# Performance work log

Measured on AMD Instinct MI355X. Metric: run time of the kernel, lower is better.

Reference implementation:

```python
"""Two layers of a hybrid decoder trunk with parallel head groups (Hymba-style).

Each layer:
  h = h + W_o concat[ A(xn), B(xn), C(xn) ],  xn = RMSNorm(h)
     A: chunked causal spatial-gating MLP (gMLP SGU, 128-position chunks, 4 heads x 128)
     B: short gated convolution  B * conv3(C * x)      (4 channel groups x 128)
     C: gated DeltaNet, short conv on q/k/v, per-head decay, chunked (8 heads x 128)
  h = h + W2 relu(W1 RMSNorm(h))^2                   (squared-ReLU MLP, 4*D)
  h = h + (p[i] W_pp) * sigmoid(RMSNorm(h) W_pg)     (per-layer input embedding)
final RMSNorm.

Inputs: x (BATCH, SEQ, D_MODEL), p (DEPTH, BATCH, SEQ, 256), per-layer weights stacked on a
leading DEPTH axis. Output: (BATCH, SEQ, D_MODEL).
"""
import math
import jax, jax.numpy as jnp
from jax import lax
import numpy as np

D_MODEL = 2048
BATCH = 4
SEQ = 4096
DEPTH = 2

PLE_DIM = 256
SG_HEADS = 4
SG_HEAD_DIM = 128
SG_WIDTH = SG_HEADS * SG_HEAD_DIM
SG_CHUNK = 128
SC_GROUPS = 4
SC_GROUP_DIM = 128
SC_WIDTH = SC_GROUPS * SC_GROUP_DIM
SC_KERNEL = 3
GDN_HEADS = 8
GDN_HEAD_DIM = 128
GDN_WIDTH = GDN_HEADS * GDN_HEAD_DIM
GDN_CONV = 4
GDN_CHUNK = 64

MIX_WIDTH = SG_WIDTH + SC_WIDTH + GDN_WIDTH
D_FF = 4 * D_MODEL
EPS = 1e-6

IN_SIZES = (2 * SG_WIDTH, 3 * SC_WIDTH, 3 * GDN_WIDTH, GDN_WIDTH, GDN_HEADS, GDN_HEADS)
IN_COLS = int(sum(IN_SIZES))
IN_SPLITS = [int(s) for s in np.cumsum(IN_SIZES)[:-1]]


def rmsnorm(x, g):
    x32 = x.astype(jnp.float32)
    y = x32 * lax.rsqrt(jnp.mean(x32 * x32, axis=-1, keepdims=True) + EPS)
    return (y * g).astype(x.dtype)


def group_rmsnorm(x, g, n_groups):
    shp = x.shape
    xg = x.reshape(shp[:-1] + (n_groups, shp[-1] // n_groups))
    y = rmsnorm(xg, g.reshape(n_groups, shp[-1] // n_groups))
    return y.reshape(shp)


def layernorm(x, g, b):
    x32 = x.astype(jnp.float32)
    mu = jnp.mean(x32, axis=-1, keepdims=True)
    var = jnp.mean(jnp.square(x32 - mu), axis=-1, keepdims=True)
    return ((x32 - mu) * lax.rsqrt(var + EPS) * g + b).astype(x.dtype)


def causal_dwconv(x, w):
    K = w.shape[0]
    S = x.shape[1]
    xp = jnp.pad(x, ((0, 0), (K - 1, 0), (0, 0)))
    y = xp[:, 0:S] * w[0]
    for j in range(1, K):
        y = y + xp[:, j:j + S] * w[j]
    return y


def spatial_gating(u, v, ln_g, ln_b, w_s, b_s):
    Bsz, S, _ = v.shape
    nc = S // SG_CHUNK
    vh = v.reshape(Bsz, nc, SG_CHUNK, SG_HEADS, SG_HEAD_DIM)
    vh = layernorm(vh, ln_g.reshape(SG_HEADS, SG_HEAD_DIM), ln_b.reshape(SG_HEADS, SG_HEAD_DIM))
    w_causal = jnp.tril(w_s)
    f = jnp.einsum('hts,bnshd->bnthd', w_causal, vh) + jnp.transpose(b_s)[None, None, :, :, None]
    return u * f.reshape(Bsz, S, SG_WIDTH)


def gated_delta_chunked(q, k, v, g, beta):
    """Gated delta rule S_t = a_t S_{t-1} (I - b_t k_t k_t^T) + b_t k_t v_t^T, o_t = S_t^T q_t.
    q, k: (B, S, H, Dk) l2-normalised; v: (B, S, H, Dv); g: (B, S, H) log decay; beta: (B, S, H).
    Computed in float32 with WY chunks of GDN_CHUNK. Returns (B, S, H, Dv)."""
    Bsz, S, H, Dk = q.shape
    Dv = v.shape[-1]
    L = GDN_CHUNK
    nc = S // L

    def chunk4(t):
        return t.reshape(Bsz, nc, L, H, t.shape[-1]).transpose(0, 3, 1, 2, 4)

    def chunk3(t):
        return t.reshape(Bsz, nc, L, H).transpose(0, 3, 1, 2)

    q = chunk4(q.astype(jnp.float32)) * (Dk ** -0.5)
    k = chunk4(k.astype(jnp.float32))
    v = chunk4(v.astype(jnp.float32))
    gc = jnp.cumsum(chunk3(g.astype(jnp.float32)), axis=-1)
    beta = chunk3(beta.astype(jnp.float32))

    incl = jnp.tril(jnp.ones((L, L), dtype=bool))
    strict = jnp.tril(jnp.ones((L, L), dtype=bool), -1)
    diff = gc[..., :, None] - gc[..., None, :]
    decay_incl = jnp.where(incl, jnp.exp(jnp.where(incl, diff, 0.0)), 0.0)
    decay_strict = jnp.where(strict, decay_incl, 0.0)

    kb = k * beta[..., None]
    vb = v * beta[..., None]
    A = jnp.einsum('bhnid,bhnjd->bhnij', kb, k) * decay_strict
    eye = jnp.eye(L, dtype=jnp.float32)
    rhs = jnp.concatenate([vb, kb * jnp.exp(gc)[..., None]], axis=-1)
    sol = lax.linalg.triangular_solve(A + eye, rhs, left_side=True, lower=True,
                                      transpose_a=False, conjugate_a=False, unit_diagonal=True)
    value, kcd = sol[..., :Dv], sol[..., Dv:]

    intra = jnp.einsum('bhnid,bhnjd->bhnij', q, k) * decay_incl
    q_exp = q * jnp.exp(gc)[..., None]
    k_tail = k * jnp.exp(gc[..., -1:] - gc)[..., None]
    g_last = jnp.exp(gc[..., -1])

    def step(state, inp):
        qe, kc, val, intra_c, kt, gl = inp
        v_new = val - jnp.einsum('bhld,bhdv->bhlv', kc, state)
        o = jnp.einsum('bhld,bhdv->bhlv', qe, state) + jnp.einsum('bhij,bhjv->bhiv', intra_c, v_new)
        state = state * gl[..., None, None] + jnp.einsum('bhld,bhlv->bhdv', kt, v_new)
        return state, o

    xs = (jnp.moveaxis(q_exp, 2, 0), jnp.moveaxis(kcd, 2, 0), jnp.moveaxis(value, 2, 0),
          jnp.moveaxis(intra, 2, 0), jnp.moveaxis(k_tail, 2, 0), jnp.moveaxis(g_last, 2, 0))
    s0 = jnp.zeros((Bsz, H, Dk, Dv), jnp.float32)
    _, o = lax.scan(step, s0, xs)
    return o.transpose(1, 0, 3, 2, 4).reshape(Bsz, S, H, Dv)


def l2norm(x):
    x32 = x.astype(jnp.float32)
    return x32 * lax.rsqrt(jnp.sum(x32 * x32, axis=-1, keepdims=True) + EPS)


def hybrid_layer(h, p_i, norm_mix, w_in, sg_ln_g, sg_ln_b, sg_w, sg_b, sc_conv, gdn_conv,
                 gdn_a_log, gdn_dt_bias, gdn_norm, out_norm_a, out_norm_b, w_o, norm_ffn,
                 w_ff1, w_ff2, norm_ple, w_ple_gate, w_ple_proj):
    Bsz, S, _ = h.shape
    xn = rmsnorm(h, norm_mix)
    proj = xn @ w_in
    sg_uv, sc_bcx, gdn_qkv, gdn_z, gdn_a, gdn_b = jnp.split(proj, IN_SPLITS, axis=-1)

    u, v = jnp.split(jax.nn.gelu(sg_uv), 2, axis=-1)
    ya = spatial_gating(u, v, sg_ln_g, sg_ln_b, sg_w, sg_b)
    ya = group_rmsnorm(ya, out_norm_a, SG_HEADS)

    gb, gc_, xin = jnp.split(sc_bcx, 3, axis=-1)
    yb = gb * causal_dwconv(gc_ * xin, sc_conv)
    yb = group_rmsnorm(yb, out_norm_b, SC_GROUPS)

    qkv = jax.nn.silu(causal_dwconv(gdn_qkv, gdn_conv))
    q, k, vv = jnp.split(qkv, 3, axis=-1)
    q = l2norm(q.reshape(Bsz, S, GDN_HEADS, GDN_HEAD_DIM))
    k = l2norm(k.reshape(Bsz, S, GDN_HEADS, GDN_HEAD_DIM))
    vv = vv.reshape(Bsz, S, GDN_HEADS, GDN_HEAD_DIM)
    g = -jnp.exp(gdn_a_log.astype(jnp.float32)) * jax.nn.softplus(
        gdn_a.astype(jnp.float32) + gdn_dt_bias.astype(jnp.float32))
    beta = jax.nn.sigmoid(gdn_b.astype(jnp.float32))
    o = gated_delta_chunked(q, k, vv, g, beta)
    z = gdn_z.reshape(Bsz, S, GDN_HEADS, GDN_HEAD_DIM).astype(jnp.float32)
    yc = (rmsnorm(o, gdn_norm) * jax.nn.silu(z)).reshape(Bsz, S, GDN_WIDTH).astype(h.dtype)

    h = h + jnp.concatenate([ya, yb, yc], axis=-1) @ w_o

    hn = rmsnorm(h, norm_ffn)
    h = h + jnp.square(jax.nn.relu(hn @ w_ff1)) @ w_ff2

    hn = rmsnorm(h, norm_ple)
    h = h + (p_i @ w_ple_proj) * jax.nn.sigmoid(hn @ w_ple_gate)
    return h


def setup_inputs(seed: int = 0) -> dict:
    key = jax.random.key(seed)
    ks = jax.random.split(key, 24)

    def nrm(k, shape, scale):
        return jax.random.normal(k, shape, jnp.float32) * scale

    def gain(k, w):
        return 1.0 + nrm(k, (DEPTH, w), 0.02)

    dt = jnp.exp(jax.random.uniform(ks[11], (DEPTH, GDN_HEADS), jnp.float32,
                                    math.log(1e-3), math.log(1e-1)))
    return {
        "x": nrm(ks[0], (BATCH, SEQ, D_MODEL), 1.0),
        "p": nrm(ks[1], (DEPTH, BATCH, SEQ, PLE_DIM), 1.0),
        "norm_mix": gain(ks[2], D_MODEL),
        "w_in": nrm(ks[3], (DEPTH, D_MODEL, IN_COLS), D_MODEL ** -0.5),
        "sg_ln_g": gain(ks[4], SG_WIDTH),
        "sg_ln_b": nrm(ks[5], (DEPTH, SG_WIDTH), 0.02),
        "sg_w": nrm(ks[6], (DEPTH, SG_HEADS, SG_CHUNK, SG_CHUNK), 0.5 * SG_CHUNK ** -0.5),
        "sg_b": 1.0 + nrm(ks[7], (DEPTH, SG_HEADS, SG_CHUNK), 0.1),
        "sc_conv": nrm(ks[8], (DEPTH, SC_KERNEL, SC_WIDTH), SC_KERNEL ** -0.5),
        "gdn_conv": nrm(ks[9], (DEPTH, GDN_CONV, 3 * GDN_WIDTH), GDN_CONV ** -0.5),
        "gdn_a_log": jnp.log(jax.random.uniform(ks[10], (DEPTH, GDN_HEADS), jnp.float32, 1.0, 16.0)),
        "gdn_dt_bias": dt + jnp.log(-jnp.expm1(-dt)),
        "gdn_norm": gain(ks[12], GDN_HEAD_DIM),
        "out_norm_a": gain(ks[13], SG_WIDTH),
        "out_norm_b": gain(ks[14], SC_WIDTH),
        "w_o": nrm(ks[15], (DEPTH, MIX_WIDTH, D_MODEL), MIX_WIDTH ** -0.5),
        "norm_ffn": gain(ks[16], D_MODEL),
        "w_ff1": nrm(ks[17], (DEPTH, D_MODEL, D_FF), D_MODEL ** -0.5),
        "w_ff2": nrm(ks[18], (DEPTH, D_FF, D_MODEL), D_FF ** -0.5),
        "norm_ple": gain(ks[19], D_MODEL),
        "w_ple_gate": nrm(ks[20], (DEPTH, D_MODEL, D_MODEL), D_MODEL ** -0.5),
        "w_ple_proj": nrm(ks[21], (DEPTH, PLE_DIM, D_MODEL), PLE_DIM ** -0.5),
        "norm_final": 1.0 + nrm(ks[22], (D_MODEL,), 0.02),
    }


def reference(x, p, norm_mix, w_in, sg_ln_g, sg_ln_b, sg_w, sg_b, sc_conv, gdn_conv,
              gdn_a_log, gdn_dt_bias, gdn_norm, out_norm_a, out_norm_b, w_o, norm_ffn,
              w_ff1, w_ff2, norm_ple, w_ple_gate, w_ple_proj, norm_final):
    h = x
    for i in range(DEPTH):
        h = hybrid_layer(h, p[i], norm_mix[i], w_in[i], sg_ln_g[i], sg_ln_b[i], sg_w[i], sg_b[i],
                         sc_conv[i], gdn_conv[i], gdn_a_log[i], gdn_dt_bias[i], gdn_norm[i],
                         out_norm_a[i], out_norm_b[i], w_o[i], norm_ffn[i], w_ff1[i], w_ff2[i],
                         norm_ple[i], w_ple_gate[i], w_ple_proj[i])
    return rmsnorm(h, norm_final)
```

## Files before the change

kernel.hip:

```cpp
#include <hip/hip_runtime.h>
#include <hip/hip_cooperative_groups.h>
#include <cstdio>
#include <cstdint>
#include <cstddef>
namespace cg = cooperative_groups;

#ifndef MK_COOP
#define MK_COOP 1
#endif

#define LAS __attribute__((address_space(3)))
typedef unsigned short bf16_t;
typedef short bf16x8 __attribute__((ext_vector_type(8)));
typedef float f32x4 __attribute__((ext_vector_type(4)));
typedef float f32x2 __attribute__((ext_vector_type(2)));
typedef unsigned u32x4 __attribute__((ext_vector_type(4)));
typedef unsigned u32x2 __attribute__((ext_vector_type(2)));

namespace pg8 {
constexpr int BM = 256, BK = 64, HALF = 128, HTB = HALF * BK * 2, STAGE_BYTES = 8 * HTB, NXCD = 8, WGM = 8;
__host__ __device__ __forceinline__ int lds_byte(int r, int c) { const int st = (r >> 4) * 2 + (c >> 5), rr = r & 15, cc = c & 31, ob = rr * 64 + cc * 2; return st * 1024 + (ob ^ (((ob >> 9) & 1) << 5)); }
__host__ __device__ __forceinline__ void stage_rc(int b, int& R, int& C) { const int st = b / 1024, sb = b % 1024, swz = sb ^ (((sb >> 9) & 1) << 5); R = (st >> 1) * 16 + swz / 64; C = (st & 1) * 32 + (swz % 64) / 2; }
__host__ __device__ __forceinline__ int perm32(int rho) { const int n = rho >> 4, i = rho & 15; return 8 * (i >> 2) + 4 * n + (i & 3); }

// ... 267 lines not shown
    LAS bf16_t* Qb = (LAS bf16_t*)(L + 17408);
    LAS float* Af = (LAS float*)(L + 34816);
    LAS float* X = (LAS float*)(L + 51200);
    LAS float* gcs = (LAS float*)(L + 116736);
    LAS float* bts = gcs + 64;
    LAS float* egc = gcs + 128;
    unsigned char* gbase = GDN + (size_t)item * GDN_ITEM;
    bf16_t* g_qexp = (bf16_t*)gbase; bf16_t* g_kcd = (bf16_t*)(gbase + 16384); bf16_t* g_ktT = (bf16_t*)(gbase + 32768);
    bf16_t* g_valT = (bf16_t*)(gbase + 49152); bf16_t* g_intra = (bf16_t*)(gbase + 65536);

    if (wave == 0) {
        const float a = AB[(size_t)(tok0 + lane) * 16 + h], bb = AB[(size_t)(tok0 + lane) * 16 + 8 + h];
        const float xs = a + dt_bias[h];
        const float sp = xs > 20.f ? xs : log1pf(__expf(xs));
        float c = -__expf(a_log[h]) * sp;
#pragma unroll
        for (int o = 1; o < 64; o <<= 1) { const float t = __shfl_up(c, o); if (lane >= o) c += t; }
        gcs[lane] = c; bts[lane] = sigmoidf_(bb); egc[lane] = __expf(c);
    }
    __syncthreads();
    if (wave < 6) {
        const int cgi = tid % 48, seg = tid / 48, which = cgi >> 4, cc = (cgi & 15) * 8;
        const int col = C_Q + which * 1024 + h * 128 + cc;
        float w[4][8];
#pragma unroll
        for (int j = 0; j < 4; ++j) { const f32x4 a = *(const f32x4*)(convw + j * 3072 + which * 1024 + h * 128 + cc), bq = *(const f32x4*)(convw + j * 3072 + which * 1024 + h * 128 + cc + 4);
            w[j][0] = a[0]; w[j][1] = a[1]; w[j][2] = a[2]; w[j][3] = a[3]; w[j][4] = bq[0]; w[j][5] = bq[1]; w[j][6] = bq[2]; w[j][7] = bq[3]; }
        float x0[8], x1[8], x2[8], x3[8];
        auto ldrow = [&](int r, float (&dst)[8]) {
            if (n * 64 + r >= 0) { const u32x4 v = *(const u32x4*)(P + (size_t)(tok0 + r) * PJ + col);
                dst[0] = bflo(v.x); dst[1] = bfhi(v.x); dst[2] = bflo(v.y); dst[3] = bfhi(v.y); dst[4] = bflo(v.z); dst[5] = bfhi(v.z); dst[6] = bflo(v.w); dst[7] = bfhi(v.w); }
            else {
#pragma unroll
                for (int e = 0; e < 8; ++e) dst[e] = 0.f; }
        };
        ldrow(seg * 8 - 3, x0); ldrow(seg * 8 - 2, x1); ldrow(seg * 8 - 1, x2);
#pragma unroll
        for (int i = 0; i < 8; ++i) {
            const int t = seg * 8 + i;
            ldrow(t, x3);
            float y[8]; float ss = 0.f;
#pragma unroll
            for (int e = 0; e < 8; ++e) { const float c = w[0][e] * x0[e] + w[1][e] * x1[e] + w[2][e] * x2[e] + w[3][e] * x3[e]; y[e] = c * sigmoidf_(c); ss += y[e] * y[e]; }
            ss += __shfl_xor(ss, 1); ss += __shfl_xor(ss, 2); ss += __shfl_xor(ss, 4); ss += __shfl_xor(ss, 8);
            const float rn = 1.0f / sqrtf(ss + EPSF);
            const float bt = bts[t], eg = egc[t];
            if (which == 0) {
                const float s = rn * 0.08838834764831845f;
                u32x4 o; o.x = pk2(y[0] * s, y[1] * s); o.y = pk2(y[2] * s, y[3] * s); o.z = pk2(y[4] * s, y[5] * s); o.w = pk2(y[6] * s, y[7] * s);
                *(LAS u32x4*)(Qb + t * 136 + cc) = o;
            } else if (which == 1) {
                u32x4 o; o.x = pk2(y[0] * rn, y[1] * rn); o.y = pk2(y[2] * rn, y[3] * rn); o.z = pk2(y[4] * rn, y[5] * rn); o.w = pk2(y[6] * rn, y[7] * rn);
                *(LAS u32x4*)(Kb + t * 136 + cc) = o;
                const float s = rn * bt * eg;
                *(LAS f32x4*)(X + t * 256 + 128 + cc) = (f32x4){y[0] * s, y[1] * s, y[2] * s, y[3] * s};
                *(LAS f32x4*)(X + t * 256 + 128 + cc + 4) = (f32x4){y[4] * s, y[5] * s, y[6] * s, y[7] * s};
            } else {
                *(LAS f32x4*)(X + t * 256 + cc) = (f32x4){y[0] * bt, y[1] * bt, y[2] * bt, y[3] * bt};
                *(LAS f32x4*)(X + t * 256 + cc + 4) = (f32x4){y[4] * bt, y[5] * bt, y[6] * bt, y[7] * bt};
            }
#pragma unroll
            for (int e = 0; e < 8; ++e) { x0[e] = x1[e]; x1[e] = x2[e]; x2[e] = x3[e]; }
        }
    }
    __syncthreads();
    {
        const int ti = wave >> 1;
        bf16x8 ak[4], aq[4];
#pragma unroll
        for (int kb = 0; kb < 4; ++kb) { ak[kb] = *(const LAS bf16x8*)(Kb + (16 * ti + c15) * 136 + 32 * kb + 8 * q4); aq[kb] = *(const LAS bf16x8*)(Qb + (16 * ti + c15) * 136 + 32 * kb + 8 * q4); }
#pragma unroll
        for (int jj = 0; jj < 2; ++jj) {
            const int tj = 2 * (wave & 1) + jj;
            f32x4 dk = (f32x4){0.f, 0.f, 0.f, 0.f}, dq = (f32x4){0.f, 0.f, 0.f, 0.f};
#pragma unroll
            for (int kb = 0; kb < 4; ++kb) { const bf16x8 bk = *(const LAS bf16x8*)(Kb + (16 * tj + c15) * 136 + 32 * kb + 8 * q4);
                dk = __builtin_amdgcn_mfma_f32_16x16x32_bf16(ak[kb], bk, dk, 0, 0, 0); dq = __builtin_amdgcn_mfma_f32_16x16x32_bf16(aq[kb], bk, dq, 0, 0, 0); }
            const int j = 16 * tj + c15; const float gj = gcs[j];
#pragma unroll
            for (int r = 0; r < 4; ++r) { const int i = 16 * ti + 4 * q4 + r;
                const float dec = (j <= i) ? __expf(fminf(gcs[i] - gj, 0.f)) : 0.f;
                Af[i * 64 + j] = (j < i) ? bts[i] * dk[r] * dec : 0.f;
                g_intra[i * 64 + kperm(j)] = (bf16_t)(pk2(dq[r] * dec, 0.f) & 0xffffu); }
        }
    }
    __syncthreads();
    if (tid < 256) {
        const int c = tid;
        float x[64];
#pragma unroll
        for (int i = 0; i < 64; ++i) {
            float a = X[i * 256 + c];
#pragma unroll
            for (int j = 0; j < i; ++j) a -= Af[i * 64 + j] * x[j];
            x[i] = a;
        }
        if (c < 128) {
#pragma unroll
            for (int k = 0; k < 8; ++k) { u32x4 o; o.x = pk2(x[8 * k], x[8 * k + 1]); o.y = pk2(x[8 * k + 2], x[8 * k + 3]); o.z = pk2(x[8 * k + 4], x[8 * k + 5]); o.w = pk2(x[8 * k + 6], x[8 * k + 7]);
                *(u32x4*)(g_valT + c * 64 + 8 * k) = o; }
        } else {
            const int pd = kperm(c - 128);
#pragma unroll
            for (int i = 0; i < 64; ++i) g_kcd[i * 128 + pd] = (bf16_t)(pk2(x[i], 0.f) & 0xffffu);
        }
    } else {
        const int t2 = tid - 256;
        {
            const int l = t2 >> 2, kb = t2 & 3; const float eg = egc[l];
#pragma unroll
            for (int k4 = 0; k4 < 4; ++k4) { float v[8];
#pragma unroll
                for (int e = 0; e < 8; ++e) { const int pos = 8 * k4 + e, qq = pos >> 3, jh = (pos >> 2) & 1, r = pos & 3; v[e] = bf2f(Qb[l * 136 + 32 * kb + 16 * jh + 4 * qq + r]) * eg; }
                u32x4 o; o.x = pk2(v[0], v[1]); o.y = pk2(v[2], v[3]); o.z = pk2(v[4], v[5]); o.w = pk2(v[6], v[7]);
                *(u32x4*)(g_qexp + l * 128 + 32 * kb + 8 * k4) = o; }
        }
        {
            const int d = t2 >> 1, kb2 = t2 & 1; const float glast = gcs[63];
#pragma unroll
            for (int k4 = 0; k4 < 4; ++k4) { float v[8];
#pragma unroll
                for (int e = 0; e < 8; ++e) { const int pos = 8 * k4 + e, qq = pos >> 3, jh = (pos >> 2) & 1, r = pos & 3; const int l = 32 * kb2 + 16 * jh + 4 * qq + r; v[e] = bf2f(Kb[l * 136 + d]) * __expf(glast - gcs[l]); }
                u32x4 o; o.x = pk2(v[0], v[1]); o.y = pk2(v[2], v[3]); o.z = pk2(v[4], v[5]); o.w = pk2(v[6], v[7]);
                *(u32x4*)(g_ktT + d * 64 + 32 * kb2 + 8 * k4) = o; }
        }
        if (t2 == 0) GL[item] = egc[63];
    }
    __syncthreads();
}

__device__ __forceinline__ void gdn_scan(LAS unsigned char* L, int bh, const unsigned char* GDN, const float* GL, const bf16_t* P, const float* gnorm, bf16_t* MIX, int tid) {
    const int h = bh & 7, b = bh >> 3;
    const int wave = tid >> 6, lane = tid & 63, q4 = lane >> 4, c15 = lane & 15;
    LAS unsigned char* Lq = L;
    LAS unsigned char* Lk = L + 17408;
    LAS unsigned char* Lt = L + 34816;
    LAS unsigned char* Li = L + 53248;
    LAS float* Lo = (LAS float*)(L + 62464);
    f32x4 S[8];
#pragma unroll
    for (int T = 0; T < 8; ++T) S[T] = (f32x4){0.f, 0.f, 0.f, 0.f};
    u32x4 pf[7];
    const int c0 = tid, c1 = tid + 512;
#define SCAN_LOAD(nn) do { const unsigned char* gb_ = GDN + (size_t)(bh * 64 + (nn)) * GDN_ITEM; \
        pf[0] = *(const u32x4*)(gb_ + c0 * 16); pf[1] = *(const u32x4*)(gb_ + c1 * 16); \
        pf[2] = *(const u32x4*)(gb_ + 16384 + c0 * 16); pf[3] = *(const u32x4*)(gb_ + 16384 + c1 * 16); \
        pf[4] = *(const u32x4*)(gb_ + 32768 + c0 * 16); pf[5] = *(const u32x4*)(gb_ + 32768 + c1 * 16); \
        pf[6] = *(const u32x4*)(gb_ + 65536 + c0 * 16); } while (0)
#define SCAN_STORE() do { \
        *(LAS u32x4*)(Lq + (c0 >> 4) * 272 + (c0 & 15) * 16) = pf[0]; *(LAS u32x4*)(Lq + (c1 >> 4) * 272 + (c1 & 15) * 16) = pf[1]; \
        *(LAS u32x4*)(Lk + (c0 >> 4) * 272 + (c0 & 15) * 16) = pf[2]; *(LAS u32x4*)(Lk + (c1 >> 4) * 272 + (c1 & 15) * 16) = pf[3]; \
        *(LAS u32x4*)(Lt + (c0 >> 3) * 144 + (c0 & 7) * 16) = pf[4]; *(LAS u32x4*)(Lt + (c1 >> 3) * 144 + (c1 & 7) * 16) = pf[5]; \
        *(LAS u32x4*)(Li + (c0 >> 3) * 144 + (c0 & 7) * 16) = pf[6]; } while (0)
    SCAN_LOAD(0); SCAN_STORE();
    __syncthreads();
    for (int n = 0; n < 64; ++n) {
        if (n + 1 < 64) SCAN_LOAD(n + 1);
        const unsigned char* gb = GDN + (size_t)(bh * 64 + n) * GDN_ITEM;
        const float gl = GL[bh * 64 + n];
        u32x2 vraw[4];
#pragma unroll
        for (int t = 0; t < 4; ++t) vraw[t] = *(const u32x2*)(gb + 49152 + ((16 * wave + c15) * 64 + 16 * t + 4 * q4) * 2);
        bf16x8 Sp[4];
#pragma unroll
        for (int kb = 0; kb < 4; ++kb) Sp[kb] = pack8(S[2 * kb], S[2 * kb + 1]);
        f32x4 Vn[4];
#pragma unroll
        for (int t = 0; t < 4; ++t) {
            f32x4 pa = (f32x4){0.f, 0.f, 0.f, 0.f};
#pragma unroll
            for (int kb = 0; kb < 4; ++kb) { const bf16x8 a = *(const LAS bf16x8*)(Lk + (16 * t + c15) * 272 + (32 * kb + 8 * q4) * 2); pa = __builtin_amdgcn_mfma_f32_16x16x32_bf16(a, Sp[kb], pa, 0, 0, 0); }
            Vn[t] = (f32x4){bflo(vraw[t].x), bfhi(vraw[t].x), bflo(vraw[t].y), bfhi(vraw[t].y)} - pa;
        }
        bf16x8 Vp[2];
        Vp[0] = pack8(Vn[0], Vn[1]); Vp[1] = pack8(Vn[2], Vn[3]);
#pragma unroll
        for (int t = 0; t < 4; ++t) {
            f32x4 o = (f32x4){0.f, 0.f, 0.f, 0.f};
#pragma unroll
            for (int kb = 0; kb < 4; ++kb) { const bf16x8 a = *(const LAS bf16x8*)(Lq + (16 * t + c15) * 272 + (32 * kb + 8 * q4) * 2); o = __builtin_amdgcn_mfma_f32_16x16x32_bf16(a, Sp[kb], o, 0, 0, 0); }
#pragma unroll
            for (int kb = 0; kb < 2; ++kb) { const bf16x8 a = *(const LAS bf16x8*)(Li + (16 * t + c15) * 144 + (32 * kb + 8 * q4) * 2); o = __builtin_amdgcn_mfma_f32_16x16x32_bf16(a, Vp[kb], o, 0, 0, 0); }
#pragma unroll
            for (int r = 0; r < 4; ++r) Lo[(16 * t + 4 * q4 + r) * 132 + 16 * wave + c15] = o[r];
        }
#pragma unroll
        for (int T = 0; T < 8; ++T) {
            f32x4 s = S[T] * gl;
#pragma unroll
            for (int kb = 0; kb < 2; ++kb) { const bf16x8 a = *(const LAS bf16x8*)(Lt + (16 * T + c15) * 144 + (32 * kb + 8 * q4) * 2); s = __builtin_amdgcn_mfma_f32_16x16x32_bf16(a, Vp[kb], s, 0, 0, 0); }
            S[T] = s;
        }
        __syncthreads();
        {
            const int l = tid >> 3, part = tid & 7; const size_t tok = (size_t)b * SEQL + n * 64 + l;
            f32x4 ov[4]; float ss = 0.f;
#pragma unroll
            for (int k = 0; k < 4; ++k) { ov[k] = *(const LAS f32x4*)(Lo + l * 132 + part * 16 + 4 * k); ss += (ov[k][0] * ov[k][0] + ov[k][1] * ov[k][1]) + (ov[k][2] * ov[k][2] + ov[k][3] * ov[k][3]); }
            ss += __shfl_xor(ss, 1); ss += __shfl_xor(ss, 2); ss += __shfl_xor(ss, 4);
            const float rstd = 1.0f / sqrtf(ss * (1.0f / 128.f) + EPSF);
            const u32x4 z0 = *(const u32x4*)(P + tok * PJ + C_Z + h * 128 + part * 16), z1 = *(const u32x4*)(P + tok * PJ + C_Z + h * 128 + part * 16 + 8);
            float zz[16] = {bflo(z0.x), bfhi(z0.x), bflo(z0.y), bfhi(z0.y), bflo(z0.z), bfhi(z0.z), bflo(z0.w), bfhi(z0.w), bflo(z1.x), bfhi(z1.x), bflo(z1.y), bfhi(z1.y), bflo(z1.z), bfhi(z1.z), bflo(z1.w), bfhi(z1.w)};
            float res[16];
#pragma unroll
            for (int k = 0; k < 4; ++k) { const f32x4 gg = *(const f32x4*)(gnorm + part * 16 + 4 * k);
#pragma unroll
                for (int e = 0; e < 4; ++e) { const float z = zz[4 * k + e]; res[4 * k + e] = ov[k][e] * rstd * gg[e] * (z * sigmoidf_(z)); } }
            u32x4 w0, w1; w0.x = pk2(res[0], res[1]); w0.y = pk2(res[2], res[3]); w0.z = pk2(res[4], res[5]); w0.w = pk2(res[6], res[7]);
            w1.x = pk2(res[8], res[9]); w1.y = pk2(res[10], res[11]); w1.z = pk2(res[12], res[13]); w1.w = pk2(res[14], res[15]);
            *(u32x4*)(MIX + tok * DM + 1024 + h * 128 + part * 16) = w0; *(u32x4*)(MIX + tok * DM + 1024 + h * 128 + part * 16 + 8) = w1;
        }
        if (n + 1 < 64) SCAN_STORE();
        __syncthreads();
    }
#undef SCAN_LOAD
#undef SCAN_STORE
}

__device__ __forceinline__ void sgu_item(LAS unsigned char* L, int item, const bf16_t* P, const float* sgw, const float* sgb, const float* lng, const float* lnb, const float* ona, bf16_t* MIX, int tid) {
    const int h = item & 3, n = (item >> 2) & 31, b = item >> 7;
    const size_t tok0 = (size_t)b * SEQL + n * 128;
    const int wave = tid >> 6, lane = tid & 63, q4 = lane >> 4, c15 = lane & 15;
    LAS bf16_t* Wl = (LAS bf16_t*)L;
    LAS bf16_t* Vt = (LAS bf16_t*)(L + 34816);
    {
        const int t = tid >> 2, s0 = (tid & 3) * 32; const float* wr = sgw + (size_t)h * 16384 + t * 128 + s0;
#pragma unroll
        for (int k = 0; k < 4; ++k) { const f32x4 a = *(const f32x4*)(wr + 8 * k), c = *(const f32x4*)(wr + 8 * k + 4); float v[8] = {a[0], a[1], a[2], a[3], c[0], c[1], c[2], c[3]};
#pragma unroll
            for (int e = 0; e < 8; ++e) v[e] = (s0 + 8 * k + e <= t) ? v[e] : 0.f;
            u32x4 o; o.x = pk2(v[0], v[1]); o.y = pk2(v[2], v[3]); o.z = pk2(v[4], v[5]); o.w = pk2(v[6], v[7]);
            *(LAS u32x4*)(Wl + t * 136 + s0 + 8 * k) = o; }
    }
    {
        const int s = tid >> 2, d0 = (tid & 3) * 32; const bf16_t* vr = P + (tok0 + s) * PJ + C_V + h * 128 + d0;
        float v[32]; float sm = 0.f;
#pragma unroll
        for (int k = 0; k < 4; ++k) { const u32x4 w = *(const u32x4*)(vr + 8 * k); v[8 * k] = bflo(w.x); v[8 * k + 1] = bfhi(w.x); v[8 * k + 2] = bflo(w.y); v[8 * k + 3] = bfhi(w.y); v[8 * k + 4] = bflo(w.z); v[8 * k + 5] = bfhi(w.z); v[8 * k + 6] = bflo(w.w); v[8 * k + 7] = bfhi(w.w); }
#pragma unroll
        for (int e = 0; e < 32; ++e) sm += v[e];
        sm += __shfl_xor(sm, 1); sm += __shfl_xor(sm, 2);
        const float mu = sm * (1.0f / 128.f); float sq = 0.f;
#pragma unroll
        for (int e = 0; e < 32; ++e) { v[e] -= mu; sq += v[e] * v[e]; }
        sq += __shfl_xor(sq, 1); sq += __shfl_xor(sq, 2);
        const float rstd = 1.0f / sqrtf(sq * (1.0f / 128.f) + EPSF);
#pragma unroll
        for (int e = 0; e < 32; ++e) { const float y = v[e] * rstd * lng[h * 128 + d0 + e] + lnb[h * 128 + d0 + e]; Vt[(d0 + e) * 136 + s] = (bf16_t)(pk2(y, 0.f) & 0xffffu); }
    }
    __syncthreads();
    {
        f32x4 D[8];
#pragma unroll
        for (int tj = 0; tj < 8; ++tj) D[tj] = (f32x4){0.f, 0.f, 0.f, 0.f};
        const int nkb = (wave >> 1) + 1;
        for (int kb = 0; kb < nkb; ++kb) {
            const bf16x8 a = *(const LAS bf16x8*)(Wl + (16 * wave + c15) * 136 + 32 * kb + 8 * q4);
#pragma unroll
            for (int tj = 0; tj < 8; ++tj) { const bf16x8 bv = *(const LAS bf16x8*)(Vt + (16 * tj + c15) * 136 + 32 * kb + 8 * q4); D[tj] = __builtin_amdgcn_mfma_f32_16x16x32_bf16(a, bv, D[tj], 0, 0, 0); }
        }
        float ss[4] = {0.f, 0.f, 0.f, 0.f};
#pragma unroll
        for (int r = 0; r < 4; ++r) { const int t = 16 * wave + 4 * q4 + r; const float bias = sgb[h * 128 + t]; const bf16_t* ur = P + (tok0 + t) * PJ + C_U + h * 128 + c15;
#pragma unroll
            for (int tj = 0; tj < 8; ++tj) { const float uu = bf2f(ur[16 * tj]); const float y = uu * (D[tj][r] + bias); D[tj][r] = y; ss[r] += y * y; } }
#pragma unroll
        for (int r = 0; r < 4; ++r) { float s = ss[r]; s += __shfl_xor(s, 1); s += __shfl_xor(s, 2); s += __shfl_xor(s, 4); s += __shfl_xor(s, 8); ss[r] = 1.0f / sqrtf(s * (1.0f / 128.f) + EPSF); }
#pragma unroll
        for (int r = 0; r < 4; ++r) { const int t = 16 * wave + 4 * q4 + r; bf16_t* orow = MIX + (tok0 + t) * DM + h * 128 + c15;
#pragma unroll
            for (int tj = 0; tj < 8; ++tj) orow[16 * tj] = (bf16_t)(pk2(D[tj][r] * ss[r] * ona[h * 128 + 16 * tj + c15], 0.f) & 0xffffu); }
    }
    __syncthreads();
}

__device__ __forceinline__ void unpack8(const u32x4 w, float (&v)[8]) { v[0] = bflo(w.x); v[1] = bfhi(w.x); v[2] = bflo(w.y); v[3] = bfhi(w.y); v[4] = bflo(w.z); v[5] = bfhi(w.z); v[6] = bflo(w.w); v[7] = bfhi(w.w); }
__device__ __forceinline__ void shortconv_token(int tok, const bf16_t* P, const float* scw, const float* onb, bf16_t* MIX, int lane) {
    const int c = lane * 8, pos = tok & (SEQL - 1);
    const bf16_t* row = P + (size_t)tok * PJ;
    float gb[8], acc[8];
    unpack8(*(const u32x4*)(row + C_GB + c), gb);
#pragma unroll
    for (int e = 0; e < 8; ++e) acc[e] = 0.f;
#pragma unroll
    for (int j = 0; j < 3; ++j) {
        const int back = 2 - j;
        if (pos - back >= 0) { float g[8], xi[8]; const bf16_t* r2 = row - (size_t)back * PJ;
            unpack8(*(const u32x4*)(r2 + C_GC + c), g); unpack8(*(const u32x4*)(r2 + C_XI + c), xi);
            const f32x4 w0 = *(const f32x4*)(scw + j * 512 + c), w1 = *(const f32x4*)(scw + j * 512 + c + 4);
#pragma unroll
            for (int e = 0; e < 4; ++e) { acc[e] += w0[e] * (g[e] * xi[e]); acc[4 + e] += w1[e] * (g[4 + e] * xi[4 + e]); } }
    }
    float ss = 0.f;
#pragma unroll
    for (int e = 0; e < 8; ++e) { acc[e] *= gb[e]; ss += acc[e] * acc[e]; }
    ss += __shfl_xor(ss, 1); ss += __shfl_xor(ss, 2); ss += __shfl_xor(ss, 4); ss += __shfl_xor(ss, 8);
    const float rstd = 1.0f / sqrtf(ss * (1.0f / 128.f) + EPSF);
    const f32x4 g0 = *(const f32x4*)(onb + c), g1 = *(const f32x4*)(onb + c + 4);
    u32x4 o; o.x = pk2(acc[0] * rstd * g0[0], acc[1] * rstd * g0[1]); o.y = pk2(acc[2] * rstd * g0[2], acc[3] * rstd * g0[3]);
    o.z = pk2(acc[4] * rstd * g1[0], acc[5] * rstd * g1[1]); o.w = pk2(acc[6] * rstd * g1[2], acc[7] * rstd * g1[3]);
    *(u32x4*)(MIX + (size_t)tok * DM + 512 + c) = o;
}

typedef const char __attribute__((address_space(4))) kchar_t;
#define KARG(field) (*(decltype(Args::field) const __attribute__((address_space(4)))*)(kp + offsetof(Args, field)))
#define PHASE_BEGIN int tid = threadIdx.x; asm volatile("" : "+v"(tid)); const int lane = tid & 63, wave = __builtin_amdgcn_readfirstlane(tid >> 6); \
    const int G = gridDim.x, bx = blockIdx.x, gw = bx * NWAVES + wave, NGW = G * NWAVES; (void)lane; (void)gw; (void)NGW; \
    kchar_t* kp = (kchar_t*)__builtin_amdgcn_kernarg_segment_ptr(); asm volatile("" : "+s"(kp)); \
    unsigned char* ws = KARG(ws); (void)ws; int l = lsel; asm volatile("" : "+s"(l));
#define WSP(T, off) ((T*)(ws + (off)))
__global__ void __launch_bounds__(NTHREADS, 2) hybrid_fwd(Args a) {
    extern __shared__ __attribute__((aligned(16))) unsigned char lds_raw[];
    LAS unsigned char* L = (LAS unsigned char*)lds_raw;
    const int lo = a.ph_lo, hi = a.ph_hi, coop = a.coop;
#ifndef PH_MASK
#define PH_MASK 0xFFFFu
#endif
#define IN(k) (((PH_MASK >> ((k) >= 20 ? 10 : (k) % 10)) & 1u) && lo <= (k) && (k) < hi)
#define SEAM() do { if (coop) cg::this_grid().sync(); else __syncthreads(); } while (0)

#pragma unroll 1
    for (int lsel = 0; lsel < 2; ++lsel) {
        const int pb = lsel * 10;
        if (IN(pb + 0)) {
            PHASE_BEGIN
            LAS float* scr = (LAS float*)(L + wave * 16384);
            constexpr int I_IN = 32 * (INP / 32), I_O = 32 * 64, I_1 = 32 * 256, I_2 = 128 * 64, I_G = 32 * 64, I_P = 4 * 64;
            constexpr int NITEMS = I_IN + I_O + I_1 + I_2 + I_G + I_P;
            for (int it = gw; it < NITEMS; it += NGW) {
                int r = it;
                if (r < I_IN) { transpose_item(KARG(w_in) + (size_t)l * DM * INC, DM, INC, INP, WSP(bf16_t, WS_WIN), scr, r, lane); continue; } r -= I_IN;
                if (r < I_O) { transpose_item(KARG(w_o) + (size_t)l * DM * DM, DM, DM, DM, WSP(bf16_t, WS_WO), scr, r, lane); continue; } r -= I_O;
                if (r < I_1) { transpose_item(KARG(w_ff1) + (size_t)l * DM * FFD, DM, FFD, FFD, WSP(bf16_t, WS_W1), scr, r, lane); continue; } r -= I_1;
                if (r < I_2) { transpose_item(KARG(w_ff2) + (size_t)l * DM * FFD, FFD, DM, DM, WSP(bf16_t, WS_W2), scr, r, lane); continue; } r -= I_2;
                if (r < I_G) { transpose_item(KARG(w_ple_gate) + (size_t)l * DM * DM, DM, DM, DM, WSP(bf16_t, WS_WG), scr, r, lane); continue; } r -= I_G;
                transpose_item(KARG(w_ple_proj) + (size_t)l * PLE * DM, PLE, DM, DM, WSP(bf16_t, WS_WP), scr, r, lane);
            }
            {
                const f32x4* src = (const f32x4*)(KARG(p) + (size_t)l * TOK * PLE); u32x2* dst = WSP(u32x2, WS_P16);
                for (int i = bx * NTHREADS + tid; i < TOK * PLE / 4; i += G * NTHREADS) { const f32x4 v = src[i]; u32x2 w; w.x = pk2(v[0], v[1]); w.y = pk2(v[2], v[3]); dst[i] = w; }
            }
            const float* hsrc = (l == 0) ? KARG(x) : (const float*)KARG(out);
            for (int m = gw; m < TOK; m += NGW) rms_row_bf16(hsrc + (size_t)m * DM, KARG(norm_mix) + l * DM, WSP(bf16_t, WS_XN) + (size_t)m * DM, lane);
        }
        if (IN(pb + 0) && IN(pb + 1)) SEAM();
        if (IN(pb + 1)) {
            PHASE_BEGIN
            pg8::Gemm g{WSP(bf16_t, WS_XN), WSP(bf16_t, WS_WIN), TOK, INP, DM}; pg8::StaticOrder S; S.init(TOK, INP, G, bx);
            EpiProj E{WSP(bf16_t, WS_BIG), WSP(float, WS_AB)};
            pg8::gemm_phase<EpiProj>(L, g, S, E, tid);
        }
        if (IN(pb + 1) && IN(pb + 2)) SEAM();
        if (IN(pb + 2)) {
            PHASE_BEGIN
            for (int it = bx; it < 2048; it += G)
                gdn_chunk_item(L, it, WSP(bf16_t, WS_BIG), WSP(float, WS_AB), KARG(gdn_conv) + (size_t)l * 4 * 3072, KARG(gdn_a_log) + l * 8, KARG(gdn_dt_bias) + l * 8, ws + WS_GDN, WSP(float, WS_GL), tid);
        }
        if (IN(pb + 2) && IN(pb + 3)) SEAM();
        if (IN(pb + 3)) {
            PHASE_BEGIN
            const int nscan = (G > 32) ? 32 : 0;
            if (bx < nscan) {
                gdn_scan(L, bx, ws + WS_GDN, WSP(float, WS_GL), WSP(bf16_t, WS_BIG), KARG(gdn_norm) + l * 128, WSP(bf16_t, WS_XN), tid);
            } else {
                if (nscan == 0) { for (int bh = bx; bh < 32; bh += G) gdn_scan(L, bh, ws + WS_GDN, WSP(float, WS_GL), WSP(bf16_t, WS_BIG), KARG(gdn_norm) + l * 128, WSP(bf16_t, WS_XN), tid); }
                const int rb = bx - nscan, RG = G - nscan;
                for (int it = rb; it < 512; it += RG)
                    sgu_item(L, it, WSP(bf16_t, WS_BIG), KARG(sg_w) + (size_t)l * 4 * 16384, KARG(sg_b) + l * 512, KARG(sg_ln_g) + l * 512, KARG(sg_ln_b) + l * 512, KARG(out_norm_a) + l * 512, WSP(bf16_t, WS_XN), tid);
                for (int tk = rb * NWAVES + wave; tk < TOK; tk += RG * NWAVES)
                    shortconv_token(tk, WSP(bf16_t, WS_BIG), KARG(sc_conv) + l * 3 * 512, KARG(out_norm_b) + l * 512, WSP(bf16_t, WS_XN), lane);
            }
        }
        if (IN(pb + 3) && IN(pb + 4)) SEAM();
        if (IN(pb + 4)) {
            PHASE_BEGIN
            pg8::Gemm g{WSP(bf16_t, WS_XN), WSP(bf16_t, WS_WO), TOK, DM, DM}; pg8::StaticOrder S; S.init(TOK, DM, G, bx);
            const float* hsrc = (l == 0) ? KARG(x) : (const float*)KARG(out);
            EpiRes E{hsrc, KARG(out)};
            pg8::gemm_phase<EpiRes>(L, g, S, E, tid);
        }
        if (IN(pb + 4) && IN(pb + 5)) SEAM();
        if (IN(pb + 5)) {
            PHASE_BEGIN
            for (int m = gw; m < TOK; m += NGW) rms_row_bf16(KARG(out) + (size_t)m * DM, KARG(norm_ffn) + l * DM, WSP(bf16_t, WS_XN) + (size_t)m * DM, lane);
        }
        if (IN(pb + 5) && IN(pb + 6)) SEAM();
        if (IN(pb + 6)) {
            PHASE_BEGIN
            pg8::Gemm g{WSP(bf16_t, WS_XN), WSP(bf16_t, WS_W1), TOK, FFD, DM}; pg8::StaticOrder S; S.init(TOK, FFD, G, bx);
            EpiRelu2 E{WSP(bf16_t, WS_BIG)};
            pg8::gemm_phase<EpiRelu2>(L, g, S, E, tid);
        }
        if (IN(pb + 6) && IN(pb + 7)) SEAM();
        if (IN(pb + 7)) {
            PHASE_BEGIN
            pg8::Gemm g{WSP(bf16_t, WS_BIG), WSP(bf16_t, WS_W2), TOK, DM, FFD}; pg8::StaticOrder S; S.init(TOK, DM, G, bx);
            EpiRes E{KARG(out), KARG(out)};
            pg8::gemm_phase<EpiRes>(L, g, S, E, tid);
        }
        if (IN(pb + 7) && IN(pb + 8)) SEAM();
        if (IN(pb + 8)) {
            PHASE_BEGIN
            for (int m = gw; m < TOK; m += NGW) rms_row_bf16(KARG(out) + (size_t)m * DM, KARG(norm_ple) + l * DM, WSP(bf16_t, WS_XN) + (size_t)m * DM, lane);
        }
        if (IN(pb + 8)) {
            __syncthreads();
            PHASE_BEGIN
            pg8::Gemm g{WSP(bf16_t, WS_P16), WSP(bf16_t, WS_WP), TOK, DM, PLE}; pg8::StaticOrder S; S.init(TOK, DM, G, bx);
            EpiPlain E{WSP(bf16_t, WS_BIG)};
            pg8::gemm_phase<EpiPlain>(L, g, S, E, tid);
        }
        if (IN(pb + 8) && IN(pb + 9)) SEAM();
        if (IN(pb + 9)) {
            PHASE_BEGIN
            pg8::Gemm g{WSP(bf16_t, WS_XN), WSP(bf16_t, WS_WG), TOK, DM, DM}; pg8::StaticOrder S; S.init(TOK, DM, G, bx);
            EpiGate E{WSP(bf16_t, WS_BIG), KARG(out)};
            pg8::gemm_phase<EpiGate>(L, g, S, E, tid);
        }
        if (IN(pb + 9) && IN(pb + 10)) SEAM();
    }
    if (IN(20)) {
        const int lsel = 0;
        PHASE_BEGIN
        for (int m = gw; m < TOK; m += NGW) rms_row_f32(KARG(out) + (size_t)m * DM, KARG(norm_final), KARG(out) + (size_t)m * DM, lane);
    }
#undef IN
#undef SEAM
}

extern "C" void kernel_launch(void* const* d_in, const int* in_sizes, int n_in, void* d_out, int out_size, void* d_ws, size_t ws_size, hipStream_t stream) {
    static int grid = 0;
    if (grid == 0) {
        if (n_in != 23 || out_size != TOK * DM || ws_size < WS_END) { fprintf(stderr, "kernel_launch: unexpected shapes (n_in %d out %d ws %zu need %zu)\n", n_in, out_size, ws_size, (size_t)WS_END); grid = -1; return; }
        int dev = 0, cus = 0, per_cu = 0;
        hipGetDevice(&dev);
        hipDeviceGetAttribute(&cus, hipDeviceAttributeMultiprocessorCount, dev);
        if (hipFuncSetAttribute((const void*)hybrid_fwd, hipFuncAttributeMaxDynamicSharedMemorySize, LDS_BYTES) != hipSuccess) { fprintf(stderr, "kernel_launch: hipFuncSetAttribute failed\n"); grid = -1; return; }
        if (hipOccupancyMaxActiveBlocksPerMultiprocessor(&per_cu, (const void*)hybrid_fwd, NTHREADS, LDS_BYTES) != hipSuccess || per_cu < 1) { fprintf(stderr, "kernel_launch: occupancy query gave %d\n", per_cu); per_cu = 1; }
        (void)hipGetLastError();
        grid = cus * per_cu;
    }
    if (grid < 0) return;
    Args a{};
    const float** f = (const float**)&a;
    for (int i = 0; i < 23; ++i) f[i] = (const float*)d_in[i];
    a.out = (float*)d_out; a.ws = (unsigned char*)d_ws;
#if MK_COOP
    a.ph_lo = 0; a.ph_hi = 21; a.coop = 1;
    void* args[] = {&a};
    hipError_t e = hipLaunchCooperativeKernel((const void*)hybrid_fwd, dim3(grid), dim3(NTHREADS), args, LDS_BYTES, stream);
    if (e != hipSuccess) fprintf(stderr, "cooperative launch failed: %s (grid %d)\n", hipGetErrorString(e), grid);
#else
    for (int ph = 0; ph < 21; ++ph) {
        a.ph_lo = ph; a.ph_hi = ph + 1; a.coop = 0;
        hipLaunchKernelGGL(hybrid_fwd, dim3(grid), dim3(NTHREADS), LDS_BYTES, stream, a);
    }
#endif
}
```

Baseline: 5.584 ms.

## Replace cooperative grid sync with hierarchical per-XCD atomic barrier

Result: faster. 5.206 ms (-6.8%).

```diff
diff --git a/kernel.hip b/kernel.hip
--- a/kernel.hip
+++ b/kernel.hip
@@ -593,6 +593,70 @@
     *(u32x4*)(MIX + (size_t)tok * DM + 512 + c) = o;
 }
 
+
+#define XB_TMO      128
+#define XB_XCNT(j)  (256  + 64 * (j))
+#define XB_XSUB(j)  (1280 + 64 * (j))
+#define XB_XGEN(j)  (2304 + 64 * (j))
+#define XB_TOP      3328
+#define XB_TOPGEN   3392
+#define XCD_BAR_WORDS 3456
+#define XB_SPIN_CAP (1u << 22)
+__device__ __forceinline__ unsigned xb_ld(unsigned* p)              { return __hip_atomic_load(p, __ATOMIC_RELAXED, __HIP_MEMORY_SCOPE_AGENT); }
+__device__ __forceinline__ unsigned xb_add(unsigned* p, unsigned v) { return __hip_atomic_fetch_add(p, v, __ATOMIC_RELAXED, __HIP_MEMORY_SCOPE_AGENT); }
+__device__ __forceinline__ unsigned xb_xcc_id() { return (unsigned)__builtin_amdgcn_s_getreg((3 << 11) | 20) & 0xFu; }
+#define XB_SPIN(cond, bar) do { unsigned _sp = 0; while (cond) { __builtin_amdgcn_s_sleep(1); \
+    if ((++_sp & 255u) == 0u) { if (xb_ld(&(bar)[XB_TMO])) break; if (_sp > XB_SPIN_CAP) { atomicAdd(&(bar)[XB_TMO], 1u); break; } } } } while (0)
+struct XcdBarrier { unsigned* bar; unsigned x; volatile LAS unsigned* st; };
+__device__ __forceinline__ XcdBarrier xcd_barrier_post(unsigned* bar, volatile LAS unsigned* st) {
+    XcdBarrier b; b.bar = bar; b.x = xb_xcc_id(); b.st = st;
+    if (threadIdx.x == 0) (void)xb_add(&bar[XB_XCNT(b.x)], 1u);
+    return b;
+}
+__device__ __forceinline__ void xcd_barrier_complete(unsigned* bar, unsigned x, unsigned& nloc, unsigned& nx) {
+    const unsigned G = gridDim.x * gridDim.y * gridDim.z;
+    unsigned sum, cnt, mine, sp = 0u;
+    for (;;) {
+        sum = 0u; cnt = 0u; mine = 0u;
+#pragma unroll
+        for (unsigned j = 0; j < 16; ++j) { const unsigned c = xb_ld(&bar[XB_XCNT(j)]); sum += c; cnt += (c > 0u) ? 1u : 0u; mine = (j == x) ? c : mine; }
+        if (sum == G) break;
+        __builtin_amdgcn_s_sleep(1);
+        if ((++sp & 255u) == 0u) { if (xb_ld(&bar[XB_TMO])) break; if (sp > XB_SPIN_CAP) { atomicAdd(&bar[XB_TMO], 1u); break; } }
+    }
+    nloc = mine > 0u ? mine : 1u; nx = cnt > 0u ? cnt : 1u;
+}
+__device__ __forceinline__ void xcd_barrier(const XcdBarrier& b) {
+    asm volatile("s_waitcnt vmcnt(0)" ::: "memory");
+    __syncthreads();
+    if (threadIdx.x == 0) {
+        unsigned* bar = b.bar;
+        __builtin_amdgcn_s_waitcnt(0);
+        unsigned nloc = b.st[0], nx = b.st[1];
+        if (nloc == 0u) { xcd_barrier_complete(bar, b.x, nloc, nx); b.st[0] = nloc; b.st[1] = nx; }
+        const unsigned old = xb_add(&bar[XB_XSUB(b.x)], 1u);
+        const unsigned gen = old / nloc;
+        if (old + 1u == (gen + 1u) * nloc) {
+            __builtin_amdgcn_fence(__ATOMIC_RELEASE, "agent");
+            asm volatile("s_waitcnt vmcnt(0)" ::: "memory");
+            const unsigned og = xb_add(&bar[XB_TOP], 1u);
+            const unsigned tg = og / nx;
+            if (og + 1u == (tg + 1u) * nx) xb_add(&bar[XB_TOPGEN], 1u);
+            else XB_SPIN(xb_ld(&bar[XB_TOPGEN]) == tg, bar);
+            __builtin_amdgcn_fence(__ATOMIC_ACQUIRE, "agent");
+            xb_add(&bar[XB_XGEN(b.x)], 1u);
+            asm volatile("s_waitcnt vmcnt(0)" ::: "memory");
+        } else {
+            XB_SPIN(xb_ld(&bar[XB_XGEN(b.x)]) == gen, bar);
+            __builtin_amdgcn_fence(__ATOMIC_ACQUIRE, "agent");
+            asm volatile("s_waitcnt vmcnt(0)" ::: "memory");
+        }
+    }
+    __syncthreads();
+}
+constexpr size_t WS_BAR = 1048576 + 65536;
+constexpr int LDS_MISC = 131072 + 320;
+
 typedef const char __attribute__((address_space(4))) kchar_t;
 #define KARG(field) (*(decltype(Args::field) const __attribute__((address_space(4)))*)(kp + offsetof(Args, field)))
 #define PHASE_BEGIN int tid = threadIdx.x; asm volatile("" : "+v"(tid)); const int lane = tid & 63, wave = __builtin_amdgcn_readfirstlane(tid >> 6); \
@@ -604,16 +668,28 @@
     extern __shared__ __attribute__((aligned(16))) unsigned char lds_raw[];
     LAS unsigned char* L = (LAS unsigned char*)lds_raw;
     const int lo = a.ph_lo, hi = a.ph_hi, coop = a.coop;
+    if (threadIdx.x < 8) ((LAS unsigned*)(L + LDS_MISC))[threadIdx.x] = 0u;
+    __syncthreads();
+    XcdBarrier xbar; xbar.bar = (unsigned*)(a.ws + WS_BAR); xbar.x = 0; xbar.st = nullptr;
+    if (coop) xbar = xcd_barrier_post((unsigned*)(a.ws + WS_BAR), (volatile LAS unsigned*)(L + LDS_MISC));
+    bool first_seam = true;
 #ifndef PH_MASK
 #define PH_MASK 0xFFFFu
 #endif
 #define IN(k) (((PH_MASK >> ((k) >= 20 ? 10 : (k) % 10)) & 1u) && lo <= (k) && (k) < hi)
-#define SEAM() do { if (coop) cg::this_grid().sync(); else __syncthreads(); } while (0)
+#ifndef PROBE_DUP
+#define PROBE_DUP 0u
+#endif
+#define NREP(k) (1 + (int)((PROBE_DUP >> (k)) & 1u))
+#ifndef PROBE_SYNC
+#define PROBE_SYNC 1
+#endif
+#define SEAM() do { if (coop) { for (int s_ = 0; s_ < PROBE_SYNC; ++s_) { if (first_seam) { cg::this_grid().sync(); first_seam = false; } else xcd_barrier(xbar); } } else __syncthreads(); } while (0)
 
 #pragma unroll 1
     for (int lsel = 0; lsel < 2; ++lsel) {
         const int pb = lsel * 10;
-        if (IN(pb + 0)) {
+        if (IN(pb + 0)) for (int rep_ = 0; rep_ < NREP(0); ++rep_) { if (rep_) __syncthreads();
             PHASE_BEGIN
             LAS float* scr = (LAS float*)(L + wave * 16384);
             constexpr int I_IN = 32 * (INP / 32), I_O = 32 * 64, I_1 = 32 * 256, I_2 = 128 * 64, I_G = 32 * 64, I_P = 4 * 64;
@@ -635,20 +711,20 @@
             for (int m = gw; m < TOK; m += NGW) rms_row_bf16(hsrc + (size_t)m * DM, KARG(norm_mix) + l * DM, WSP(bf16_t, WS_XN) + (size_t)m * DM, lane);
         }
         if (IN(pb + 0) && IN(pb + 1)) SEAM();
-        if (IN(pb + 1)) {
+        if (IN(pb + 1)) for (int rep_ = 0; rep_ < NREP(1); ++rep_) { if (rep_) __syncthreads();
             PHASE_BEGIN
             pg8::Gemm g{WSP(bf16_t, WS_XN), WSP(bf16_t, WS_WIN), TOK, INP, DM}; pg8::StaticOrder S; S.init(TOK, INP, G, bx);
             EpiProj E{WSP(bf16_t, WS_BIG), WSP(float, WS_AB)};
             pg8::gemm_phase<EpiProj>(L, g, S, E, tid);
         }
         if (IN(pb + 1) && IN(pb + 2)) SEAM();
-        if (IN(pb + 2)) {
+        if (IN(pb + 2)) for (int rep_ = 0; rep_ < NREP(2); ++rep_) { if (rep_) __syncthreads();
             PHASE_BEGIN
             for (int it = bx; it < 2048; it += G)
                 gdn_chunk_item(L, it, WSP(bf16_t, WS_BIG), WSP(float, WS_AB), KARG(gdn_conv) + (size_t)l * 4 * 3072, KARG(gdn_a_log) + l * 8, KARG(gdn_dt_bias) + l * 8, ws + WS_GDN, WSP(float, WS_GL), tid);
         }
         if (IN(pb + 2) && IN(pb + 3)) SEAM();
-        if (IN(pb + 3)) {
+        if (IN(pb + 3)) for (int rep_ = 0; rep_ < NREP(3); ++rep_) { if (rep_) __syncthreads();
             PHASE_BEGIN
             const int nscan = (G > 32) ? 32 : 0;
             if (bx < nscan) {
@@ -663,7 +739,7 @@
             }
         }
         if (IN(pb + 3) && IN(pb + 4)) SEAM();
-        if (IN(pb + 4)) {
+        if (IN(pb + 4)) for (int rep_ = 0; rep_ < NREP(4); ++rep_) { if (rep_) __syncthreads();
             PHASE_BEGIN
             pg8::Gemm g{WSP(bf16_t, WS_XN), WSP(bf16_t, WS_WO), TOK, DM, DM}; pg8::StaticOrder S; S.init(TOK, DM, G, bx);
             const float* hsrc = (l == 0) ? KARG(x) : (const float*)KARG(out);
@@ -671,30 +747,30 @@
             pg8::gemm_phase<EpiRes>(L, g, S, E, tid);
         }
         if (IN(pb + 4) && IN(pb + 5)) SEAM();
-        if (IN(pb + 5)) {
+        if (IN(pb + 5)) for (int rep_ = 0; rep_ < NREP(5); ++rep_) { if (rep_) __syncthreads();
             PHASE_BEGIN
             for (int m = gw; m < TOK; m += NGW) rms_row_bf16(KARG(out) + (size_t)m * DM, KARG(norm_ffn) + l * DM, WSP(bf16_t, WS_XN) + (size_t)m * DM, lane);
         }
         if (IN(pb + 5) && IN(pb + 6)) SEAM();
-        if (IN(pb + 6)) {
+        if (IN(pb + 6)) for (int rep_ = 0; rep_ < NREP(6); ++rep_) { if (rep_) __syncthreads();
             PHASE_BEGIN
             pg8::Gemm g{WSP(bf16_t, WS_XN), WSP(bf16_t, WS_W1), TOK, FFD, DM}; pg8::StaticOrder S; S.init(TOK, FFD, G, bx);
             EpiRelu2 E{WSP(bf16_t, WS_BIG)};
             pg8::gemm_phase<EpiRelu2>(L, g, S, E, tid);
         }
         if (IN(pb + 6) && IN(pb + 7)) SEAM();
-        if (IN(pb + 7)) {
+        if (IN(pb + 7)) for (int rep_ = 0; rep_ < NREP(7); ++rep_) { if (rep_) __syncthreads();
             PHASE_BEGIN
             pg8::Gemm g{WSP(bf16_t, WS_BIG), WSP(bf16_t, WS_W2), TOK, DM, FFD}; pg8::StaticOrder S; S.init(TOK, DM, G, bx);
             EpiRes E{KARG(out), KARG(out)};
             pg8::gemm_phase<EpiRes>(L, g, S, E, tid);
         }
         if (IN(pb + 7) && IN(pb + 8)) SEAM();
-        if (IN(pb + 8)) {
+        if (IN(pb + 8)) for (int rep_ = 0; rep_ < NREP(8); ++rep_) {
             PHASE_BEGIN
             for (int m = gw; m < TOK; m += NGW) rms_row_bf16(KARG(out) + (size_t)m * DM, KARG(norm_ple) + l * DM, WSP(bf16_t, WS_XN) + (size_t)m * DM, lane);
         }
-        if (IN(pb + 8)) {
+        if (IN(pb + 8)) for (int rep_ = 0; rep_ < NREP(10); ++rep_) {
             __syncthreads();
             PHASE_BEGIN
             pg8::Gemm g{WSP(bf16_t, WS_P16), WSP(bf16_t, WS_WP), TOK, DM, PLE}; pg8::StaticOrder S; S.init(TOK, DM, G, bx);
@@ -702,7 +778,7 @@
             pg8::gemm_phase<EpiPlain>(L, g, S, E, tid);
         }
         if (IN(pb + 8) && IN(pb + 9)) SEAM();
-        if (IN(pb + 9)) {
+        if (IN(pb + 9)) for (int rep_ = 0; rep_ < NREP(9); ++rep_) { if (rep_) __syncthreads();
             PHASE_BEGIN
             pg8::Gemm g{WSP(bf16_t, WS_XN), WSP(bf16_t, WS_WG), TOK, DM, DM}; pg8::StaticOrder S; S.init(TOK, DM, G, bx);
             EpiGate E{WSP(bf16_t, WS_BIG), KARG(out)};
@@ -737,6 +813,7 @@
     for (int i = 0; i < 23; ++i) f[i] = (const float*)d_in[i];
     a.out = (float*)d_out; a.ws = (unsigned char*)d_ws;
 #if MK_COOP
+    if (hipMemsetAsync((char*)d_ws + WS_BAR, 0, 16384, stream) != hipSuccess) { fprintf(stderr, "kernel_launch: memset failed\n"); return; }
     a.ph_lo = 0; a.ph_hi = 21; a.coop = 1;
     void* args[] = {&a};
     hipError_t e = hipLaunchCooperativeKernel((const void*)hybrid_fwd, dim3(grid), dim3(NTHREADS), args, LDS_BYTES, stream);
```
